# Kernel optimization log

Measured on AMD Instinct MI355X. Metric: run time of the kernel, lower is better.

Reference implementation:

```python
"""One inference step (prompt group + sample group, shared weights) of a 4-layer hybrid causal decoder trunk.

Layer i uses token mixer (i mod 2): even layers = chunked causal gMLP spatial gating (mixer A),
odd layers = multi-scale causal pooling mixer (mixer B). Every layer is followed by a gated
ConvFFN channel mixer (causal depthwise conv, width 3, on the gate branch). Pre-RMSNorm before
every sub-layer, plain residual adds, one final RMSNorm.

Inputs:
  x_prompt        (BATCH, SEQ, D_MODEL)            positions 0..SEQ-1
  x_sample        (DEC_BATCH, DEC_SEQ, D_MODEL)    positions PAST_LEN..PAST_LEN+DEC_SEQ-1
  state_pool      (N_B, DEC_BATCH, POOL_BUF, D_MODEL)  last 15 normed input rows of each pooling layer
  state_ffn_conv  (DEPTH, DEC_BATCH, CONV_W-1, D_FF)   last 2 gate up-projected rows of each ConvFFN
  weights (see setup_inputs)
Outputs (tuple):
  y_prompt            (BATCH, SEQ, D_MODEL)
  y_sample            (DEC_BATCH, DEC_SEQ, D_MODEL)
  gmlp_v_sample       (N_A, DEC_BATCH, DEC_SEQ, D_V)      normed v rows of the open chunk starting at PAST_LEN
  pool_prompt         (N_B, BATCH, POOL_BUF, D_MODEL)
  pool_sample         (N_B, DEC_BATCH, POOL_BUF, D_MODEL)
  ffn_conv_prompt     (DEPTH, BATCH, CONV_W-1, D_FF)
  ffn_conv_sample     (DEPTH, DEC_BATCH, CONV_W-1, D_FF)
"""
import jax, jax.numpy as jnp
from jax import lax

D_MODEL = 1024
BATCH = 8
SEQ = 2048
DEPTH = 4
DEC_BATCH = 128
DEC_SEQ = 4
PAST_LEN = 16384

EPS = 1e-6
N_A = (DEPTH + 1) // 2
N_B = DEPTH // 2
CHUNK = 128
D_V = 2 * D_MODEL
H_A = 8
HD_A = D_V // H_A
POOL_WINDOWS = (2, 4, 8, 16)
N_POOL_GROUPS = len(POOL_WINDOWS)
GD_B = D_MODEL // N_POOL_GROUPS
POOL_BUF = max(POOL_WINDOWS) - 1
D_FF = 2816
CONV_W = 3


def rmsnorm(x, g):
    xf = x.astype(jnp.float32)
    y = xf * lax.rsqrt(jnp.mean(xf * xf, axis=-1, keepdims=True) + EPS)
    return (y * g.astype(jnp.float32)).astype(x.dtype)


def gmlp_mixer(h, w_in, g_v, w_s, b_s, w_out):
    """Chunked causal spatial gating. h: (B,T,D); chunks start at position 0 of h (128-aligned)."""
    B, T, _ = h.shape
    z = jax.nn.gelu(jnp.einsum('btd,de->bte', h, w_in))
    u, v = jnp.split(z, 2, axis=-1)
    v = rmsnorm(v, g_v)
    n_chunks = -(-T // CHUNK)
    pad = n_chunks * CHUNK - T
    vp = jnp.pad(v, ((0, 0), (0, pad), (0, 0))).reshape(B, n_chunks, CHUNK, H_A, HD_A)
    mask = jnp.tril(jnp.ones((CHUNK, CHUNK), dtype=w_s.dtype))
    ws = w_s * mask[None]
    s = jnp.einsum('hij,bcjhe->bcihe', ws, vp) + jnp.transpose(b_s)[None, None, :, :, None]
    s = s.reshape(B, n_chunks * CHUNK, D_V)[:, :T]
    y = jnp.einsum('bte,ed->btd', u * s, w_out)
    return y, v


def pool_mixer(h, buf, start_pos, w_pool, scale):
    """Multi-scale trailing mean minus identity. h: (B,T,D); buf: (B,POOL_BUF,D) previous rows."""
    B, T, D = h.shape
    L = POOL_BUF
    hc = jnp.concatenate([buf.astype(h.dtype), h], axis=1).astype(jnp.float32)
    c = jnp.pad(jnp.cumsum(hc, axis=1), ((0, 0), (1, 0), (0, 0)))
    pos = start_pos + jnp.arange(T)
    end = c[:, L + 1:]
    means = []
    for g, w in enumerate(POOL_WINDOWS):
        sl = slice(g * GD_B, (g + 1) * GD_B)
        begin = c[:, L + 1 - w:L + 1 - w + T, sl]
        cnt = jnp.minimum(w, pos + 1).astype(jnp.float32)[None, :, None]
        means.append((end[..., sl] - begin) / cnt)
    mean = jnp.concatenate(means, axis=-1)
    p = (mean - hc[:, L:]).astype(h.dtype).reshape(B, T, N_POOL_GROUPS, GD_B)
    y = jnp.einsum('btgc,gce->btge', p, w_pool).reshape(B, T, D)
    return y * scale, hc[:, -L:].astype(h.dtype)


def conv_ffn(h, buf, w_gate, w_val, conv_w, conv_b, w_down):
    """Gated FFN with causal depthwise conv (width 3) on the gate branch before SiLU."""
    T = h.shape[1]
    a = jnp.einsum('btd,df->btf', h, w_gate)
    val = jnp.einsum('btd,df->btf', h, w_val)
    ac = jnp.concatenate([buf.astype(a.dtype), a], axis=1)
    conv = conv_b + conv_w[0] * ac[:, 0:T]
    for k in range(1, CONV_W):
        conv = conv + conv_w[k] * ac[:, k:k + T]
    y = jnp.einsum('btf,fd->btd', jax.nn.silu(conv) * val, w_down)
    return y, ac[:, -(CONV_W - 1):]


def trunk(x, start_pos, pool_bufs, conv_bufs, norm_mix, norm_ffn, norm_final,
          w_in_a, g_v_a, w_s_a, b_s_a, w_out_a, w_pool_b, scale_b,
          w_gate, w_val, conv_w, conv_b, w_down):
    v_rows, pool_new, conv_new = [], [], []
    for i in range(DEPTH):
        h = rmsnorm(x, norm_mix[i])
        j = i // 2
        if i % 2 == 0:
            y, v = gmlp_mixer(h, w_in_a[j], g_v_a[j], w_s_a[j], b_s_a[j], w_out_a[j])
            v_rows.append(v)
        else:
            y, pb = pool_mixer(h, pool_bufs[j], start_pos, w_pool_b[j], scale_b[j])
            pool_new.append(pb)
        x = x + y
        h = rmsnorm(x, norm_ffn[i])
        y, cb = conv_ffn(h, conv_bufs[i], w_gate[i], w_val[i], conv_w[i], conv_b[i], w_down[i])
        conv_new.append(cb)
        x = x + y
    return rmsnorm(x, norm_final), jnp.stack(v_rows), jnp.stack(pool_new), jnp.stack(conv_new)


def setup_inputs(seed: int = 0) -> dict:
    key = jax.random.key(seed)
    ks = jax.random.split(key, 20)
    f32 = jnp.float32
    nrm = lambda k, shape, s: jax.random.normal(k, shape, f32) * s
    return {
        "x_prompt": nrm(ks[0], (BATCH, SEQ, D_MODEL), 1.0),
        "x_sample": nrm(ks[1], (DEC_BATCH, DEC_SEQ, D_MODEL), 1.0),
        "state_pool": nrm(ks[2], (N_B, DEC_BATCH, POOL_BUF, D_MODEL), 1.0),
        "state_ffn_conv": nrm(ks[3], (DEPTH, DEC_BATCH, CONV_W - 1, D_FF), 0.5),
        "norm_mix": 1.0 + nrm(ks[4], (DEPTH, D_MODEL), 0.05),
        "norm_ffn": 1.0 + nrm(ks[5], (DEPTH, D_MODEL), 0.05),
        "norm_final": 1.0 + nrm(ks[6], (D_MODEL,), 0.05),
        "w_in_a": nrm(ks[7], (N_A, D_MODEL, 2 * D_V), D_MODEL ** -0.5),
        "g_v_a": 1.0 + nrm(ks[8], (N_A, D_V), 0.05),
        "w_s_a": nrm(ks[9], (N_A, H_A, CHUNK, CHUNK), CHUNK ** -0.5),
        "b_s_a": 1.0 + nrm(ks[10], (N_A, H_A, CHUNK), 0.05),
        "w_out_a": nrm(ks[11], (N_A, D_V, D_MODEL), D_V ** -0.5),
        "w_pool_b": nrm(ks[12], (N_B, N_POOL_GROUPS, GD_B, GD_B), GD_B ** -0.5),
        "scale_b": 1.0 + nrm(ks[13], (N_B, D_MODEL), 0.1),
        "w_gate": nrm(ks[14], (DEPTH, D_MODEL, D_FF), D_MODEL ** -0.5),
        "w_val": nrm(ks[15], (DEPTH, D_MODEL, D_FF), D_MODEL ** -0.5),
        "conv_w": nrm(ks[16], (DEPTH, CONV_W, D_FF), CONV_W ** -0.5),
        "conv_b": nrm(ks[17], (DEPTH, D_FF), 0.01),
        "w_down": nrm(ks[18], (DEPTH, D_FF, D_MODEL), D_FF ** -0.5),
    }


def reference(x_prompt, x_sample, state_pool, state_ffn_conv, norm_mix, norm_ffn, norm_final,
              w_in_a, g_v_a, w_s_a, b_s_a, w_out_a, w_pool_b, scale_b,
              w_gate, w_val, conv_w, conv_b, w_down):
    weights = (norm_mix, norm_ffn, norm_final, w_in_a, g_v_a, w_s_a, b_s_a, w_out_a,
               w_pool_b, scale_b, w_gate, w_val, conv_w, conv_b, w_down)
    pool0 = jnp.zeros((N_B, BATCH, POOL_BUF, D_MODEL), x_prompt.dtype)
    conv0 = jnp.zeros((DEPTH, BATCH, CONV_W - 1, D_FF), x_prompt.dtype)
    y_prompt, _, pool_prompt, ffn_conv_prompt = trunk(x_prompt, 0, pool0, conv0, *weights)
    y_sample, gmlp_v_sample, pool_sample, ffn_conv_sample = trunk(
        x_sample, PAST_LEN, state_pool, state_ffn_conv, *weights)
    return (y_prompt, y_sample, gmlp_v_sample, pool_prompt, pool_sample, ffn_conv_prompt, ffn_conv_sample)
```

## Files before the change

### kernel.hip

```cpp
#include <hip/hip_runtime.h>
#include <cstdio>
#include <cstdint>
namespace pg8 {
#define PG8_LAS __attribute__((address_space(3)))
typedef unsigned short bf16_t;
typedef short bf16x8 __attribute__((ext_vector_type(8)));
typedef float f32x4 __attribute__((ext_vector_type(4)));
typedef unsigned u32x4 __attribute__((ext_vector_type(4)));
constexpr int BM = 256, BK = 64, HALF = 128, HTB = HALF * BK * 2  , STAGE_BYTES = 8 * HTB, NXCD = 8, WGM = 8;

__host__ __device__ __forceinline__ int lds_byte(int r, int c) { const int st = (r >> 4) * 2 + (c >> 5), rr = r & 15, cc = c & 31, ob = rr * 64 + cc * 2; return st * 1024 + (ob ^ (((ob >> 9) & 1) << 5)); }
__host__ __device__ __forceinline__ void stage_rc(int b, int& R, int& C) { const int st = b / 1024, sb = b % 1024, swz = sb ^ (((sb >> 9) & 1) << 5); R = (st >> 1) * 16 + swz / 64; C = (st & 1) * 32 + (swz % 64) / 2; }
__host__ __device__ __forceinline__ int perm32(int rho) { const int n = rho >> 4, i = rho & 15; return 8 * (i >> 2) + 4 * n + (i & 3); }

struct Unit { int pm, pn; };
struct Gemm { const bf16_t* A; const bf16_t* Bt; int M, N, K; };

struct StaticOrder {
    int nM, nN, nwg, G, c;
    __host__ __device__ void init(int M, int N, int G_, int c_) { nM = M / BM; nN = N / BM; nwg = nM * nN; G = G_; c = c_; }
    __host__ __device__ bool next(int i, Unit& u) const {
        const long L = (long)i * G + c; if (L >= nwg) return false;
        int wgid = (int)L; { const int q = nwg / NXCD, r = nwg % NXCD, xcd = wgid % NXCD, off = wgid / NXCD; wgid = (xcd < r ? xcd * (q + 1) : r * (q + 1) + (xcd - r) * q) + off; }
        const int nig = WGM * nN, gid = wgid / nig, fm = gid * WGM, gsz = (nM - fm) < WGM ? (nM - fm) : WGM;
// ... 145 lines not shown
constexpr size_t WS_WM = 264 * MiB;
constexpr size_t WS_END = 265 * MiB;

constexpr int LDS_BYTES = 155648;
constexpr int MISC_OFF = 155648 - 256;

#define GAS __attribute__((address_space(1)))
#define LAS __attribute__((address_space(3)))
typedef unsigned short bf16;
typedef unsigned v4u __attribute__((ext_vector_type(4)));
typedef unsigned v2u __attribute__((ext_vector_type(2)));
typedef float f32x4 __attribute__((ext_vector_type(4)));
typedef float f32x2 __attribute__((ext_vector_type(2)));
typedef short bf16x8 __attribute__((ext_vector_type(8)));
typedef __bf16 bf16x2_t __attribute__((ext_vector_type(2)));
#define LDS_WAIT() asm volatile("s_waitcnt lgkmcnt(0)" ::: "memory")
#define VM_WAIT() asm volatile("s_waitcnt vmcnt(0)" ::: "memory")

__device__ __forceinline__ unsigned pk2(float lo, float hi) { f32x2 v = {lo, hi}; bf16x2_t b = __builtin_convertvector(v, bf16x2_t); return __builtin_bit_cast(unsigned, b); }
__device__ __forceinline__ float bf_lo(unsigned w) { return __builtin_bit_cast(float, w << 16); }
__device__ __forceinline__ float bf_hi(unsigned w) { return __builtin_bit_cast(float, w & 0xffff0000u); }
__device__ __forceinline__ float wave_sum(float v) {
#pragma unroll
    for (int o = 1; o < 64; o <<= 1) v += __shfl_xor(v, o);
    return v;
}
__device__ __forceinline__ float sum4(f32x4 a) { return (a.x + a.y) + (a.z + a.w); }
__device__ __forceinline__ float dot4(f32x4 a) { return (a.x * a.x + a.y * a.y) + (a.z * a.z + a.w * a.w); }
__device__ __forceinline__ float rowscale16(const float* rss, int row) {
    const f32x4 a = *(const f32x4*)(rss + (size_t)row * 4);
    return __builtin_amdgcn_rsqf(sum4(a) * (1.0f / 1024.0f) + EPS);
}
__device__ __forceinline__ float gelu_t(float x) {
    const float e = __builtin_amdgcn_exp2f(x * (-2.3022082f + -0.1029432f * x * x));
    return x * __builtin_amdgcn_rcpf(1.0f + e);
}
__device__ __forceinline__ float silu_f(float x) {
    const float e = __builtin_amdgcn_exp2f(x * -1.4426950409f);
    return x * __builtin_amdgcn_rcpf(1.0f + e);
}
template <int CTRL> __device__ __forceinline__ float dppf(float old, float src) {
    return __builtin_bit_cast(float, __builtin_amdgcn_update_dpp(__builtin_bit_cast(int, old), __builtin_bit_cast(int, src), CTRL, 0xf, 0xf, false));
}


struct EpiG1 {
    static constexpr bool PERM = true, AFTER_DRAIN = false;
    bf16* U; bf16* V; const float* rss; float* vss;
    __device__ __forceinline__ void operator()(const f32x4 (&acc)[2][2][4][2], const pg8::Unit& u, int wr, int wc, int fr, int fq) const {
        const bool isv = u.pn >= 8;
        bf16* base = isv ? V : U;
        const int col0 = (u.pn & 7) * 256 + wc * 32 + 8 * fq;
        float rrs[2][4];
#pragma unroll
        for (int ai = 0; ai < 2; ++ai)
#pragma unroll
            for (int m = 0; m < 4; ++m) rrs[ai][m] = rowscale16(rss, u.pm * 256 + ai * 128 + wr * 64 + m * 16 + fr);
#pragma unroll
        for (int ai = 0; ai < 2; ++ai)
#pragma unroll
            for (int m = 0; m < 4; ++m) {
                const int row = u.pm * 256 + ai * 128 + wr * 64 + m * 16 + fr;
                const float rr = rrs[ai][m];
                float ss = 0.f;
                bf16* rowp = base + (size_t)row * DV + col0;
#pragma unroll
                for (int bj = 0; bj < 2; ++bj) {
                    f32x4 v0 = acc[ai][bj][m][0] * rr, v1 = acc[ai][bj][m][1] * rr;
#pragma unroll
                    for (int j = 0; j < 4; ++j) { v0[j] = gelu_t(v0[j]); v1[j] = gelu_t(v1[j]); }
                    ss += dot4(v0) + dot4(v1);
                    v4u w; w.x = pk2(v0[0], v0[1]); w.y = pk2(v0[2], v0[3]); w.z = pk2(v1[0], v1[1]); w.w = pk2(v1[2], v1[3]);
                    *(v4u*)(rowp + bj * 128) = w;
                }
                if (isv) {
                    ss += __shfl_xor(ss, 16); ss += __shfl_xor(ss, 32);
                    if (fq == 0) vss[(size_t)row * 32 + (u.pn - 8) * 4 + wc] = ss;
                }
            }
    }
};

struct EpiRes {
    static constexpr bool PERM = false, AFTER_DRAIN = false;
    float* X; bf16* XB; float* rss_out; float* xh; int dry; LAS float* red;
    __device__ __forceinline__ void operator()(const f32x4 (&acc)[2][2][4][2], const pg8::Unit& u, int wr, int wc, int fr, int fq) const {
        if (dry) return;
        const int col0 = u.pn * 256 + wc * 32 + 4 * fq;
#pragma unroll
        for (int ai = 0; ai < 2; ++ai)
#pragma unroll
            for (int m = 0; m < 4; ++m) {
                const int row = u.pm * 256 + ai * 128 + wr * 64 + m * 16 + fr;
                float* xr = X + (size_t)row * DM + col0; bf16* br = XB + (size_t)row * DM + col0;
                float ss = 0.f;
                const bool hal = xh != nullptr && (row & 255) >= 241 && u.pm < 63;
                float* hr = xh + ((size_t)(u.pm + 1) * 15 + ((row & 255) - 241)) * DM + col0;
#pragma unroll
                for (int bj = 0; bj < 2; ++bj)
#pragma unroll
                    for (int n = 0; n < 2; ++n) {
                        const int o = bj * 128 + n * 16;
                        f32x4 x = *(const f32x4*)(xr + o); x += acc[ai][bj][m][n];
                        *(f32x4*)(xr + o) = x; ss += dot4(x);
                        v2u w; w.x = pk2(x[0], x[1]); w.y = pk2(x[2], x[3]); *(v2u*)(br + o) = w;
                        if (hal) *(f32x4*)(hr + o) = x;
                    }
                ss += __shfl_xor(ss, 16); ss += __shfl_xor(ss, 32);
                if (fq == 0) red[(ai * 128 + wr * 64 + m * 16 + fr) * 4 + wc] = ss;
            }
        LDS_WAIT(); __builtin_amdgcn_s_barrier(); asm volatile("" ::: "memory");
        const int t = (wr * 4 + wc) * 64 + fq * 16 + fr;
        if (t < 256) { const f32x4 v = *(const LAS f32x4*)(red + t * 4); rss_out[(size_t)(u.pm * 256 + t) * 4 + u.pn] = sum4(v); }
    }
};

struct EpiGate {
    static constexpr bool PERM = true, AFTER_DRAIN = false;
    unsigned char* ws; float* out; const float* rss; const float* cw; const float* cb; const float* state; int layer;
    __device__ __forceinline__ void operator()(const f32x4 (&acc)[2][2][4][2], const pg8::Unit& u, int wr, int wc, int fr, int fq) const {
        bf16* GT = (bf16*)(ws + WS_GT); float* tail = (float*)(ws + WS_TAIL); float* head = (float*)(ws + WS_HEAD);
        float* out_cp = out + O_CP + (size_t)layer * 8 * 2 * DFF; float* out_cs = out + O_CS + (size_t)layer * 128 * 2 * DFF;
        const int f0 = u.pn * 128 + wc * 32 + 8 * fq;
        f32x4 w0[2], w1[2], w2[2], bb[2];
#pragma unroll
        for (int n = 0; n < 2; ++n) { w0[n] = *(const f32x4*)(cw + f0 + 4 * n); w1[n] = *(const f32x4*)(cw + DFF + f0 + 4 * n); w2[n] = *(const f32x4*)(cw + 2 * DFF + f0 + 4 * n); bb[n] = *(const f32x4*)(cb + f0 + 4 * n); }
        const bool prompt = u.pm < 64;
#pragma unroll
        for (int ai = 0; ai < 2; ++ai) {
            float rrs[4];
#pragma unroll
            for (int m = 0; m < 4; ++m) rrs[m] = rowscale16(rss, u.pm * 256 + ai * 128 + wr * 64 + m * 16 + fr);
            f32x4 prev[2];
            prev[0] = (f32x4){0.f, 0.f, 0.f, 0.f}; prev[1] = prev[0];
#pragma unroll
            for (int m = 0; m < 4; ++m) {
                const int row = u.pm * 256 + ai * 128 + wr * 64 + m * 16 + fr;
                f32x4 a[2], v[2], g[2];
#pragma unroll
                for (int n = 0; n < 2; ++n) {
                    a[n] = acc[ai][0][m][n] * rrs[m]; v[n] = acc[ai][1][m][n] * rrs[m];
                    f32x4 a1, a2;
                    if (prompt) {
#pragma unroll
                        for (int k = 0; k < 4; ++k) {
                            const float t1 = dppf<0x121>(0.f, prev[n][k]), t2 = dppf<0x122>(0.f, prev[n][k]);
                            a1[k] = dppf<0x111>(t1, a[n][k]);
                            a2[k] = dppf<0x112>(t2, a[n][k]);
                        }
                    } else {
                        const int bs = (row - MP) >> 2, t = fr & 3;
                        const float* s0p = state + ((size_t)bs * 2 + 0) * DFF + f0 + 4 * n;
                        const f32x4 s0 = *(const f32x4*)s0p, s1 = *(const f32x4*)(s0p + DFF);
#pragma unroll
                        for (int k = 0; k < 4; ++k) {
                            const float x1 = dppf<0x111>(0.f, a[n][k]), x2 = dppf<0x112>(0.f, a[n][k]);
                            a1[k] = (t == 0) ? s1[k] : x1;
                            a2[k] = (t == 0) ? s0[k] : ((t == 1) ? s1[k] : x2);
                        }
                    }
                    const f32x4 cv = bb[n] + w0[n] * a2 + w1[n] * a1 + w2[n] * a[n];
#pragma unroll
                    for (int k = 0; k < 4; ++k) g[n][k] = silu_f(cv[k]) * v[n][k];
                    prev[n] = a[n];
                }
                v4u w; w.x = pk2(g[0][0], g[0][1]); w.y = pk2(g[0][2], g[0][3]); w.z = pk2(g[1][0], g[1][1]); w.w = pk2(g[1][2], g[1][3]);
                *(v4u*)(GT + (size_t)row * DFF + f0) = w;
                if (prompt) {
                    const int G = row >> 6;
                    if (m == 0 && fr < 2) { float* hp = head + ((size_t)G * 4 + fr) * DFF + f0; *(f32x4*)hp = a[0]; *(f32x4*)(hp + 4) = a[1]; *(f32x4*)(hp + 2 * DFF) = v[0]; *(f32x4*)(hp + 2 * DFF + 4) = v[1]; }
                    if (m == 3 && fr >= 14) {
                        float* tp = tail + ((size_t)G * 2 + (fr - 14)) * DFF + f0; *(f32x4*)tp = a[0]; *(f32x4*)(tp + 4) = a[1];
                        if ((row & (SEQ - 1)) >= SEQ - 2) { float* op = out_cp + ((size_t)(row >> 11) * 2 + (fr - 14)) * DFF + f0; *(f32x4*)op = a[0]; *(f32x4*)(op + 4) = a[1]; }
                    }
                } else {
                    const int t = fr & 3;
                    if (t >= 2) { float* op = out_cs + ((size_t)((row - MP) >> 2) * 2 + (t - 2)) * DFF + f0; *(f32x4*)op = a[0]; *(f32x4*)(op + 4) = a[1]; }
                }
            }
        }
    }
};
#define XB_TMO      128
#define XB_XCNT(j)  (256  + 64 * (j))
#define XB_XSUB(j)  (1280 + 64 * (j))
#define XB_XGEN(j)  (2304 + 64 * (j))
#define XB_TOP      3328
#define XB_TOPGEN   3392
#define XCD_BAR_WORDS 3456
#define XB_SPIN_CAP (1u << 18)
// ... 19 lines not shown
    unsigned sum, cnt, mine, sp = 0u;
    for (;;) {
        sum = 0u; cnt = 0u; mine = 0u;
#pragma unroll
        for (unsigned j = 0; j < 16; ++j) { const unsigned c = xb_ld(&bar[XB_XCNT(j)]); sum += c; cnt += (c > 0u) ? 1u : 0u; mine = (j == x) ? c : mine; }
        if (sum == G) break;
        __builtin_amdgcn_s_sleep(1);
        if ((++sp & 255u) == 0u) { if (xb_ld(&bar[XB_TMO])) break; if (sp > XB_SPIN_CAP) { atomicAdd(&bar[XB_TMO], 1u); break; } }
    }
    nloc = mine > 0u ? mine : 1u; nx = cnt > 0u ? cnt : 1u;
}

__device__ __forceinline__ void xcd_barrier(const XcdBarrier& b) {
    asm volatile("s_waitcnt vmcnt(0)" ::: "memory");
    __syncthreads();
    if (threadIdx.x == 0) {
        unsigned* bar = b.bar;
        __builtin_amdgcn_s_waitcnt(0);
        unsigned nloc = b.st[0], nx = b.st[1];
        if (nloc == 0u) { xcd_barrier_complete(bar, b.x, nloc, nx); b.st[0] = nloc; b.st[1] = nx; }
        const unsigned old = xb_add(&bar[XB_XSUB(b.x)], 1u);
        const unsigned gen = old / nloc;
        if (old + 1u == (gen + 1u) * nloc) {
            __builtin_amdgcn_fence(__ATOMIC_RELEASE, "agent");
            asm volatile("s_waitcnt vmcnt(0)" ::: "memory");
            const unsigned og = xb_add(&bar[XB_TOP], 1u);
            const unsigned tg = og / nx;
            if (og + 1u == (tg + 1u) * nx) xb_add(&bar[XB_TOPGEN], 1u);
            else XB_SPIN(xb_ld(&bar[XB_TOPGEN]) == tg, bar);
            __builtin_amdgcn_fence(__ATOMIC_ACQUIRE, "agent");
            xb_add(&bar[XB_XGEN(b.x)], 1u);
            asm volatile("s_waitcnt vmcnt(0)" ::: "memory");
        } else {
            XB_SPIN(xb_ld(&bar[XB_XGEN(b.x)]) == gen, bar);
            __builtin_amdgcn_fence(__ATOMIC_ACQUIRE, "agent");
            asm volatile("s_waitcnt vmcnt(0)" ::: "memory");
        }
    }
    __syncthreads();
}

struct Args { const float* in[19]; float* out; unsigned char* ws; int ph_lo, ph_hi, use_bar, pad; };
enum { I_XP = 0, I_XS, I_SPOOL, I_SCONV, I_NMIX, I_NFFN, I_NFIN, I_WIN, I_GV, I_WS, I_BS, I_WOUT, I_WPOOL, I_SCALE, I_WGATE, I_WVAL, I_CW, I_CB, I_WDOWN };

__device__ __forceinline__ void transpose_item(const float* W, int ldw, int K, bf16* WT, int wt_row0, const float* gk, LAS float* scr, int kb, int nb, int lane) {
    const int k0 = 64 * kb, n0 = 32 * nb;
#pragma unroll 8
    for (int i = 0; i < 32; ++i) { const int kk = 2 * i + (lane >> 5); scr[kk * 33 + (lane & 31)] = W[(size_t)(k0 + kk) * ldw + n0 + (lane & 31)]; }
    LDS_WAIT(); asm volatile("" ::: "memory");
    const int c = lane & 7;
    float g[8];
#pragma unroll
    for (int t = 0; t < 8; ++t) g[t] = gk ? gk[k0 + 8 * c + t] : 1.0f;
#pragma unroll
    for (int j = 0; j < 4; ++j) { const int n = (lane >> 3) + 8 * j; const LAS float* s = scr + (8 * c) * 33 + n;
        v4u o; o.x = pk2(s[0 * 33] * g[0], s[1 * 33] * g[1]); o.y = pk2(s[2 * 33] * g[2], s[3 * 33] * g[3]); o.z = pk2(s[4 * 33] * g[4], s[5 * 33] * g[5]); o.w = pk2(s[6 * 33] * g[6], s[7 * 33] * g[7]);
        *(v4u*)(WT + (size_t)(wt_row0 + n) * K + k0 + 8 * c) = o; }
    LDS_WAIT(); asm volatile("" ::: "memory");
}

__device__ __forceinline__ void phase_prologue(const Args& A, LAS unsigned char* lds, int G) {
    int tid_ = threadIdx.x; asm volatile("" : "+v"(tid_)); const int tid = tid_, lane = tid & 63, wave = __builtin_amdgcn_readfirstlane(tid >> 6);
    LAS float* scr = (LAS float*)(lds + wave * 16384);
    const int gw = blockIdx.x * NWAVES + wave, NGW = G * NWAVES;
    bf16* WIN = (bf16*)(A.ws + WS_WIN); bf16* WOUT = (bf16*)(A.ws + WS_WOUT); bf16* WGV = (bf16*)(A.ws + WS_WGV); bf16* WDN = (bf16*)(A.ws + WS_WDN); bf16* WPL = (bf16*)(A.ws + WS_WPL);
    constexpr int N_IN = 2 * 2048, N_OUT = 2 * 1024, N_GV = 4 * 2816, N_DN = 4 * 1408, N_PL = 8 * 32, NITEMS = N_IN + N_OUT + N_GV + N_DN + N_PL;
    for (int it = gw; it < NITEMS; it += NGW) {
        int r = it;
        if (r < N_IN) { const int j = r / 2048; r %= 2048; const int kb = r / 128, nb = r % 128;
            transpose_item(A.in[I_WIN] + (size_t)j * DM * NIN, NIN, DM, WIN + (size_t)j * NIN * DM, 32 * nb, A.in[I_NMIX] + (2 * j) * DM, scr, kb, nb, lane); continue; }
        r -= N_IN;
        if (r < N_OUT) { const int j = r / 1024; r %= 1024; const int kb = r / 32, nb = r % 32;
            transpose_item(A.in[I_WOUT] + (size_t)j * DV * DM, DM, DV, WOUT + (size_t)j * DM * DV, 32 * nb, nullptr, scr, kb, nb, lane); continue; }
        r -= N_OUT;
        if (r < N_GV) { const int i = r / 2816; r %= 2816; const int isval = r / 1408; r %= 1408; const int kb = r / 88, nb = r % 88; const int f0 = 32 * nb;
            transpose_item((isval ? A.in[I_WVAL] : A.in[I_WGATE]) + (size_t)i * DM * DFF, DFF, DM, WGV + (size_t)i * NGV * DM, 256 * (f0 >> 7) + 128 * isval + (f0 & 127), A.in[I_NFFN] + i * DM, scr, kb, nb, lane); continue; }
        r -= N_GV;
        if (r < N_DN) { const int i = r / 1408; r %= 1408; const int kb = r / 32, nb = r % 32;
            transpose_item(A.in[I_WDOWN] + (size_t)i * DFF * DM, DM, DFF, WDN + (size_t)i * DM * DFF, 32 * nb, nullptr, scr, kb, nb, lane); continue; }
        r -= N_DN;
        { const int jg = r / 32; r %= 32; const int kb = r / 8, nb = r % 8;
            transpose_item(A.in[I_WPOOL] + (size_t)jg * 65536, 256, 256, WPL + (size_t)jg * 65536, 32 * nb, nullptr, scr, kb, nb, lane); }
    }
    float* X = A.out + O_Y; bf16* XB = (bf16*)(A.ws + WS_XB); float* rss0 = (float*)(A.ws + WS_RSS0);
    for (int m = gw; m < MT; m += NGW) {
        const float* src = m < MP ? A.in[I_XP] + (size_t)m * DM : A.in[I_XS] + (size_t)(m - MP) * DM;
        f32x4 v[4]; float ss[4];
#pragma unroll
        for (int j = 0; j < 4; ++j) { v[j] = *(const f32x4*)(src + 256 * j + 4 * lane); ss[j] = wave_sum(dot4(v[j])); }
#pragma unroll
        for (int j = 0; j < 4; ++j) { *(f32x4*)(X + (size_t)m * DM + 256 * j + 4 * lane) = v[j]; v2u w; w.x = pk2(v[j][0], v[j][1]); w.y = pk2(v[j][2], v[j][3]); *(v2u*)(XB + (size_t)m * DM + 256 * j + 4 * lane) = w; }
        if (lane == 0) *(f32x4*)(rss0 + (size_t)m * 4) = (f32x4){ss[0], ss[1], ss[2], ss[3]};
    }
    { const float* wsa = A.in[I_WS]; bf16* wm = (bf16*)(A.ws + WS_WM);
      for (int idx = blockIdx.x * 512 + tid; idx < 2 * 2 * 8 * 16384; idx += G * 512) { const int j = idx & 127, i = (idx >> 7) & 127, h = (idx >> 14) & 7, var = (idx >> 17) & 1, l = idx >> 18;
          const float* wh = wsa + ((size_t)l * 8 + h) * 16384; float w;
          if (var == 0) w = (j <= i) ? wh[i * 128 + j] : 0.f;
          else w = ((i >> 2) == (j >> 2) && (j & 3) <= (i & 3)) ? wh[(i & 3) * 128 + (j & 3)] : 0.f;
          wm[idx] = (bf16)(pk2(w, 0.f) & 0xffffu); } }
    { const f32x4* sp = (const f32x4*)A.in[I_SPOOL]; f32x4* op = (f32x4*)(A.out + O_PS);
      const size_t tot = (size_t)256 * 2816, stride = (size_t)G * 512;
      for (size_t i = (size_t)blockIdx.x * 512 + tid; i < tot; i += stride) { const size_t jb = i / 2816, r = i % 2816; op[jb * 3840 + r] = sp[jb * 3840 + 1024 + r]; } }
}

__device__ __forceinline__ unsigned vs_off(unsigned row, unsigned ch) { return 256u * row + 16u * (ch ^ (((row & 3u) << 2) | ((row >> 2) & 3u))); }
typedef short v4i16_t __attribute__((ext_vector_type(4)));
__device__ __forceinline__ void phase_spatial(const Args& A, LAS unsigned char* lds, int G, int jl, int dry) {
    int tid_ = threadIdx.x; asm volatile("" : "+v"(tid_)); const int tid = tid_, lane = tid & 63, wave = __builtin_amdgcn_readfirstlane(tid >> 6), fr = lane & 15, fq = lane >> 4;
    LAS unsigned char* VS = lds;
    LAS bf16* WM = (LAS bf16*)(lds + 65536);
    LAS float* RV = (LAS float*)(lds + 65536 + 34816);
    bf16* U = (bf16*)(A.ws + WS_U); const bf16* V = (const bf16*)(A.ws + WS_V); const float* vss = (const float*)(A.ws + WS_VSS);
    const bf16* wmp = (const bf16*)(A.ws + WS_WM) + (size_t)jl * 2 * 8 * 16384;
    const float* bsv = A.in[I_BS] + jl * 8 * 128; const float* gv = A.in[I_GV] + jl * DV;
    float* ogv = A.out + O_GV + (size_t)jl * MS * DV;
    const unsigned tq = (lane & 15) >> 2, tp = lane & 3;
    for (int item = blockIdx.x; item < 132 * 8; item += G) {
        const int c = item >> 3, h = item & 7, R0 = 128 * c; const bool sample = c >= 128;
        if (tid < 128) { const f32x4* p = (const f32x4*)(vss + (size_t)(R0 + tid) * 32); float s = 0.f;
#pragma unroll
            for (int q = 0; q < 8; ++q) s += sum4(p[q]);
            RV[tid] = __builtin_amdgcn_rsqf(s * (1.0f / 2048.0f) + EPS); }
#pragma unroll
        for (int it = 0; it < 8; ++it) { const int idx = tid + 512 * it, j = idx >> 5, c16 = idx & 31;
            const v4u v = *(const v4u*)(V + (size_t)(R0 + j) * DV + 256 * h + 8 * c16);
            *(LAS v4u*)(VS + (c16 >> 4) * 32768 + vs_off(j, c16 & 15)) = v; }
        __syncthreads();
        const bf16* wh = wmp + ((size_t)(sample ? 8 : 0) + h) * 16384;
#pragma unroll
        for (int it = 0; it < 4; ++it) { const int idx = tid + 512 * it, i = idx >> 4, j8 = (idx & 15) * 8;
            const v4u w = *(const v4u*)(wh + i * 128 + j8);
            const f32x4 ra = *(const LAS f32x4*)(RV + j8), rb = *(const LAS f32x4*)(RV + j8 + 4);
            v4u o; o.x = pk2(bf_lo(w.x) * ra[0], bf_hi(w.x) * ra[1]); o.y = pk2(bf_lo(w.y) * ra[2], bf_hi(w.y) * ra[3]);
            o.z = pk2(bf_lo(w.z) * rb[0], bf_hi(w.z) * rb[1]); o.w = pk2(bf_lo(w.w) * rb[2], bf_hi(w.w) * rb[3]);
            *(LAS v4u*)(WM + i * 136 + j8) = o; }
        __syncthreads();
        f32x4 acc[8][2];
#pragma unroll
        for (int rb = 0; rb < 8; ++rb) { acc[rb][0] = (f32x4){0.f, 0.f, 0.f, 0.f}; acc[rb][1] = (f32x4){0.f, 0.f, 0.f, 0.f}; }
        LAS unsigned char* vsub = VS + (wave >> 2) * 32768;
#pragma unroll
        for (int ks = 0; ks < 4; ++ks) {
            bf16x8 bfr[2];
#pragma unroll
            for (int cb = 0; cb < 2; ++cb) {
                const unsigned r0 = 32 * ks + 8 * fq + tq, ch = 4 * (wave & 3) + tp;
                const v4i16_t lo = __builtin_amdgcn_ds_read_tr16_b64_v4i16((LAS v4i16_t*)(vsub + vs_off(r0, ch) + 8 * cb));
                const v4i16_t hi = __builtin_amdgcn_ds_read_tr16_b64_v4i16((LAS v4i16_t*)(vsub + vs_off(r0 + 4, ch) + 8 * cb));
                bfr[cb] = (bf16x8){lo[0], lo[1], lo[2], lo[3], hi[0], hi[1], hi[2], hi[3]};
            }
#pragma unroll
            for (int rb = 0; rb < 8; ++rb) { const bf16x8 afr = *(const LAS bf16x8*)(WM + (16 * rb + fr) * 136 + 32 * ks + 8 * fq);
                acc[rb][0] = __builtin_amdgcn_mfma_f32_16x16x32_bf16(bfr[0], afr, acc[rb][0], 0, 0, 0);
                acc[rb][1] = __builtin_amdgcn_mfma_f32_16x16x32_bf16(bfr[1], afr, acc[rb][1], 0, 0, 0); }
        }
        const int e = 256 * h + 32 * wave + 8 * fq;
        const f32x4 g0 = *(const f32x4*)(gv + e), g1 = *(const f32x4*)(gv + e + 4);
#pragma unroll
        for (int rb = 0; rb < 8; ++rb) { const int i = 16 * rb + fr, row = R0 + i; const float bi = bsv[h * 128 + (sample ? (i & 3) : i)];
            bf16* up = U + (size_t)row * DV + e; const v4u uu = *(const v4u*)up;
            const f32x4 s0 = g0 * acc[rb][0] + bi, s1 = g1 * acc[rb][1] + bi;
            v4u w; w.x = pk2(bf_lo(uu.x) * s0[0], bf_hi(uu.x) * s0[1]); w.y = pk2(bf_lo(uu.y) * s0[2], bf_hi(uu.y) * s0[3]);
            w.z = pk2(bf_lo(uu.z) * s1[0], bf_hi(uu.z) * s1[1]); w.w = pk2(bf_lo(uu.w) * s1[2], bf_hi(uu.w) * s1[3]);
            if (!dry) *(v4u*)up = w; }
        if (sample && !dry) {
            for (int idx = tid; idx < 4096; idx += 512) { const int j = idx >> 5, e8 = (idx & 31) * 8; const int ee = 256 * h + e8;
                const v4u v = *(const v4u*)(V + (size_t)(R0 + j) * DV + ee); const float rv = RV[j];
                const f32x4 ga = *(const f32x4*)(gv + ee), gb = *(const f32x4*)(gv + ee + 4);
                float* o = ogv + (size_t)(R0 - MP + j) * DV + ee;
                *(f32x4*)o = (f32x4){bf_lo(v.x) * rv * ga[0], bf_hi(v.x) * rv * ga[1], bf_lo(v.y) * rv * ga[2], bf_hi(v.y) * rv * ga[3]};
                *(f32x4*)(o + 4) = (f32x4){bf_lo(v.z) * rv * gb[0], bf_hi(v.z) * rv * gb[1], bf_lo(v.w) * rv * gb[2], bf_hi(v.w) * rv * gb[3]}; }
        }
        __syncthreads();
    }
}

__device__ __forceinline__ void phase_fixup(const Args& A, int G, int layer) {
    const float* tail = (const float*)(A.ws + WS_TAIL); const float* head = (const float*)(A.ws + WS_HEAD); bf16* GT = (bf16*)(A.ws + WS_GT);
    const float* cw = A.in[I_CW] + (size_t)layer * 3 * DFF; const float* cb = A.in[I_CB] + (size_t)layer * DFF;
    const int tot = 256 * 2 * 704;
    for (int idx = blockIdx.x * 512 + threadIdx.x; idx < tot; idx += G * 512) {
        const int Gr = idx / 1408, rem = idx % 1408, r = rem / 704, f = 4 * (rem % 704);
        if ((Gr & 31) == 0) continue;
        const f32x4 t0 = *(const f32x4*)(tail + ((size_t)(Gr - 1) * 2 + 0) * DFF + f), t1 = *(const f32x4*)(tail + ((size_t)(Gr - 1) * 2 + 1) * DFF + f);
        const f32x4 h0 = *(const f32x4*)(head + ((size_t)Gr * 4 + 0) * DFF + f), h1 = *(const f32x4*)(head + ((size_t)Gr * 4 + 1) * DFF + f);
        const f32x4 vv = *(const f32x4*)(head + ((size_t)Gr * 4 + 2 + r) * DFF + f);
        const f32x4 w0 = *(const f32x4*)(cw + f), w1 = *(const f32x4*)(cw + DFF + f), w2 = *(const f32x4*)(cw + 2 * DFF + f), bb = *(const f32x4*)(cb + f);
        const f32x4 cv = r == 0 ? bb + w0 * t0 + w1 * t1 + w2 * h0 : bb + w0 * t1 + w1 * h0 + w2 * h1;
        v2u w; w.x = pk2(silu_f(cv[0]) * vv[0], silu_f(cv[1]) * vv[1]); w.y = pk2(silu_f(cv[2]) * vv[2], silu_f(cv[3]) * vv[3]);
        *(v2u*)(GT + (size_t)(64 * Gr + r) * DFF + f) = w;
    }
}

__device__ __forceinline__ void phase_pool(const Args& A, LAS unsigned char* lds, int G, int layer, const float* rss_in, float* rss_out, int dry) {
    int tid_ = threadIdx.x; asm volatile("" : "+v"(tid_)); const int tid = tid_, lane = tid & 63, wave = __builtin_amdgcn_readfirstlane(tid >> 6), fr = lane & 15, fq = lane >> 4;
    const int jl = layer >> 1;
    LAS bf16* P = (LAS bf16*)lds;
    LAS float* RR = (LAS float*)(lds + 143616);
    LAS float* RED = (LAS float*)(lds + 143616 + 1280);
    float* X = A.out + O_Y; bf16* XB = (bf16*)(A.ws + WS_XB); const float* XH = (const float*)(A.ws + WS_XH);
    const float* gain = A.in[I_NMIX] + (size_t)layer * DM; const float* scale = A.in[I_SCALE] + (size_t)jl * DM;
    const float* spool = A.in[I_SPOOL] + (size_t)jl * 128 * 15 * DM;
    float* opp = A.out + O_PP + (size_t)jl * 8 * 15 * DM; float* ops = A.out + O_PS + (size_t)jl * 128 * 15 * DM;
    for (int item = blockIdx.x; item < 256; item += G) {
        const int slot = item >> 2, g = item & 3, W = 2 << g, R0 = 256 * slot;
        const bool seq_start = (slot & 7) == 0, seq_end = (slot & 7) == 7;
        const bf16* wp = (const bf16*)(A.ws + WS_WPL) + ((size_t)jl * 4 + g) * 65536;
        bf16x8 bfr[2][8];
#pragma unroll
        for (int cb = 0; cb < 2; ++cb)
#pragma unroll
            for (int ks = 0; ks < 8; ++ks) bfr[cb][ks] = *(const bf16x8*)(wp + (size_t)(32 * wave + 8 * (fr >> 2) + 4 * cb + (fr & 3)) * 256 + 32 * ks + 8 * fq);
        if (tid < 279) { float v;
            if (tid < 271) { const int local = tid - 15; v = (local >= 0 || !seq_start) ? rowscale16(rss_in, R0 + local) : 0.f; }
            else v = rowscale16(rss_in, MP + 8 * slot + (tid - 271));
            RR[tid] = v; }
        __syncthreads();
        const int ch = 256 * g + 4 * lane;
        const f32x4 gain4 = *(const f32x4*)(gain + ch);
        const float invW = 1.0f / (float)W;
        {
            const int r0 = 32 * wave;
            const float* xc = X + (size_t)R0 * DM + ch; const float* xhc = XH + (size_t)slot * 15 * DM + ch;
#define HROW(local) (((local) >= 0 ? *(const f32x4*)(xc + (ptrdiff_t)(local) * DM) : (seq_start ? (f32x4){0.f, 0.f, 0.f, 0.f} : *(const f32x4*)(xhc + (ptrdiff_t)((local) + 15) * DM))) * RR[(local) + 15] * gain4)
            f32x4 s = {0.f, 0.f, 0.f, 0.f};
            for (int rr = r0 - (W - 1); rr < r0; ++rr) s += HROW(rr);
#pragma unroll 8
            for (int rr = r0; rr < r0 + 32; ++rr) {
                const f32x4 a = HROW(rr); s += a;
                const int t = (R0 + rr) & (SEQ - 1); const float inv = (t + 1 < W) ? 1.0f / (float)(t + 1) : invW;
                const f32x4 pv = s * inv - a;
                v2u w; w.x = pk2(pv[0], pv[1]); w.y = pk2(pv[2], pv[3]);
                *(LAS v2u*)(P + rr * 264 + 4 * lane) = w;
                if (seq_end && rr >= 241 && !dry) *(f32x4*)(opp + ((size_t)(slot >> 3) * 15 + (rr - 241)) * DM + ch) = a;
                const int rb = rr - W + 1;
                s -= HROW(rb);
            }
#undef HROW
        }
        {
            const int srow = wave, b = 2 * slot + (srow >> 2), t = srow & 3, grow = MP + 8 * slot + srow;
            f32x4 s = {0.f, 0.f, 0.f, 0.f}, a0 = s;
            for (int d = 0; d < W; ++d) { const int k = t - d; f32x4 v;
                if (k >= 0) v = *(const f32x4*)(X + (size_t)(grow - d) * DM + ch) * RR[271 + srow - d] * gain4;
                else v = *(const f32x4*)(spool + ((size_t)b * 15 + (15 + k)) * DM + ch);
                if (d == 0) a0 = v;
                s += v; }
            const f32x4 pv = s * invW - a0;
            v2u w; w.x = pk2(pv[0], pv[1]); w.y = pk2(pv[2], pv[3]);
            *(LAS v2u*)(P + (256 + srow) * 264 + 4 * lane) = w;
            *(LAS v2u*)(P + (264 + srow) * 264 + 4 * lane) = (v2u){0u, 0u};
            if (!dry) *(f32x4*)(ops + ((size_t)b * 15 + 11 + t) * DM + ch) = a0;
        }
        __syncthreads();
        const int ce = 256 * g + 32 * wave + 8 * fq;
        const f32x4 sc0 = *(const f32x4*)(scale + ce), sc1 = *(const f32x4*)(scale + ce + 4);
#pragma unroll 2
        for (int rb = 0; rb < 17; ++rb) {
            f32x4 acc0 = {0.f, 0.f, 0.f, 0.f}, acc1 = acc0;
#pragma unroll
            for (int ks = 0; ks < 8; ++ks) { const bf16x8 afr = *(const LAS bf16x8*)(P + (16 * rb + fr) * 264 + 32 * ks + 8 * fq);
                acc0 = __builtin_amdgcn_mfma_f32_16x16x32_bf16(bfr[0][ks], afr, acc0, 0, 0, 0);
                acc1 = __builtin_amdgcn_mfma_f32_16x16x32_bf16(bfr[1][ks], afr, acc1, 0, 0, 0); }
            const int lrow = 16 * rb + fr; const bool valid = lrow < 264;
            const int grow = lrow < 256 ? R0 + lrow : (valid ? MP + 8 * slot + (lrow - 256) : 0);
            float* xp = X + (size_t)grow * DM + ce;
            f32x4 x0 = *(const f32x4*)xp, x1 = *(const f32x4*)(xp + 4);
            x0 += acc0 * sc0; x1 += acc1 * sc1;
            float ss = dot4(x0) + dot4(x1);
            ss += __shfl_xor(ss, 16); ss += __shfl_xor(ss, 32);
            if (valid && !dry) { *(f32x4*)xp = x0; *(f32x4*)(xp + 4) = x1;
                v4u w; w.x = pk2(x0[0], x0[1]); w.y = pk2(x0[2], x0[3]); w.z = pk2(x1[0], x1[1]); w.w = pk2(x1[2], x1[3]);
                *(v4u*)(XB + (size_t)grow * DM + ce) = w; }
            if (fq == 0) RED[lrow * 8 + wave] = ss;
        }
        __syncthreads();
        if (tid < 264 && !dry) { const int grow = tid < 256 ? R0 + tid : MP + 8 * slot + (tid - 256);
            const LAS f32x4* rp = (const LAS f32x4*)(RED + tid * 8); const float s = sum4(rp[0]) + sum4(rp[1]);
            rss_out[(size_t)grow * 4 + g] = s; }
        __syncthreads();
    }
}

__device__ __forceinline__ void phase_final(const Args& A, int G) {
    int tid_ = threadIdx.x; asm volatile("" : "+v"(tid_)); const int tid = tid_, lane = tid & 63, wave = __builtin_amdgcn_readfirstlane(tid >> 6);
    float* X = A.out + O_Y; const float* gf = A.in[I_NFIN];
    for (int m = blockIdx.x * NWAVES + wave; m < MT; m += G * NWAVES) {
        f32x4 v[4]; float s = 0.f;
#pragma unroll
        for (int j = 0; j < 4; ++j) { v[j] = *(const f32x4*)(X + (size_t)m * DM + 256 * j + 4 * lane); s += dot4(v[j]); }
        const float rr = __builtin_amdgcn_rsqf(wave_sum(s) * (1.0f / 1024.0f) + EPS);
#pragma unroll
        for (int j = 0; j < 4; ++j) { const f32x4 gg = *(const f32x4*)(gf + 256 * j + 4 * lane); *(f32x4*)(X + (size_t)m * DM + 256 * j + 4 * lane) = v[j] * rr * gg; }
    }
}

enum { T_PRO = 0, T_G1, T_SP, T_G3, T_G5, T_FX, T_G6, T_PL, T_FIN };
#ifndef PHASE_MASK
#define PHASE_MASK 255
#endif
#ifndef PROBE_TYPE
#define PROBE_TYPE -1
#endif
#ifndef N_LAUNCH_SPLIT
#define N_LAUNCH_SPLIT 0
#endif

__global__ void __launch_bounds__(NWAVES * 64, 2) fwd_kernel(Args args) {
    extern __shared__ __attribute__((aligned(16))) unsigned char lds_raw[];
    LAS unsigned char* lds = (LAS unsigned char*)lds_raw;
    volatile LAS unsigned* MISC = (volatile LAS unsigned*)(lds + MISC_OFF);
    const int tid = threadIdx.x, G = gridDim.x;
    if (tid < 64) MISC[tid] = 0u;
    __syncthreads();
    unsigned* barw = (unsigned*)(args.ws + WS_CTL) + 1024;
    XcdBarrier bar; bar.bar = barw; bar.x = 0; bar.st = nullptr;
    if (args.use_bar) bar = xcd_barrier_post(barw, MISC + 8);

#pragma nounroll
    for (int ph = args.ph_lo; ph < args.ph_hi; ++ph) {
        float* X = args.out + O_Y; bf16* XB = (bf16*)(args.ws + WS_XB);
        float* rss0 = (float*)(args.ws + WS_RSS0); float* rss1 = (float*)(args.ws + WS_RSS1);
        bf16* U = (bf16*)(args.ws + WS_U); bf16* V = (bf16*)(args.ws + WS_V); bf16* GT = (bf16*)(args.ws + WS_GT);
        int type, layer;
        if (ph == 0) { type = T_PRO; layer = 0; }
        else if (ph == NPHASE - 1) { type = T_FIN; layer = 0; }
        else { const int q = ph - 1, lp = q / 10, r = q % 10;
            if (r < 6) { layer = 2 * lp; type = T_G1 + r; }
            else { layer = 2 * lp + 1; type = r == 6 ? T_PL : (r == 7 ? T_G5 : (r == 8 ? T_FX : T_G6)); } }
        const int jl = layer >> 1;
        const int nrep = (type == PROBE_TYPE) ? 2 : 1;
        for (int rep = 0; rep < nrep; ++rep) {
        const int dry = rep + 1 < nrep;
        if (type == T_PRO && (PHASE_MASK & 1)) phase_prologue(args, lds, G);
        else if (type == T_G1 && (PHASE_MASK & 2)) {
            pg8::Gemm g{XB, (const bf16*)(args.ws + WS_WIN) + (size_t)jl * NIN * DM, MT, NIN, DM}; pg8::StaticOrder S; S.init(MT, NIN, G, (int)blockIdx.x);
            EpiG1 E{U, V, rss0, (float*)(args.ws + WS_VSS)};
            pg8::gemm_phase<EpiG1, pg8::StaticOrder, true, true>(lds, g, S, E);
        }
        else if (type == T_SP && (PHASE_MASK & 4)) phase_spatial(args, lds, G, jl, dry);
        else if ((type == T_G3 || type == T_G6) && (PHASE_MASK & 8)) {
            const bool g3 = type == T_G3;
            pg8::Gemm g{g3 ? U : GT, g3 ? (const bf16*)(args.ws + WS_WOUT) + (size_t)jl * DM * DV : (const bf16*)(args.ws + WS_WDN) + (size_t)layer * DM * DFF, MT, DM, g3 ? DV : DFF};
            pg8::StaticOrder S; S.init(MT, DM, G, (int)blockIdx.x);
            EpiRes E{X, XB, g3 ? rss1 : rss0, (!g3 && (layer & 1) == 0) ? (float*)(args.ws + WS_XH) : nullptr, dry, (LAS float*)(lds + 131072)};
            pg8::gemm_phase<EpiRes, pg8::StaticOrder, true, true>(lds, g, S, E);
        }
        else if (type == T_G5 && (PHASE_MASK & 16)) {
            pg8::Gemm g{XB, (const bf16*)(args.ws + WS_WGV) + (size_t)layer * NGV * DM, MT, NGV, DM}; pg8::StaticOrder S; S.init(MT, NGV, G, (int)blockIdx.x);
            EpiGate E{args.ws, args.out, rss1, args.in[I_CW] + (size_t)layer * 3 * DFF, args.in[I_CB] + (size_t)layer * DFF, args.in[I_SCONV] + (size_t)layer * 128 * 2 * DFF, layer};
            pg8::gemm_phase<EpiGate, pg8::StaticOrder, true, true>(lds, g, S, E);
        }
        else if (type == T_FX && (PHASE_MASK & 32)) phase_fixup(args, G, layer);
        else if (type == T_PL && (PHASE_MASK & 64)) phase_pool(args, lds, G, layer, rss0, rss1, dry);
        else if (PHASE_MASK & 128) phase_final(args, G);
        }
        if (ph + 1 < args.ph_hi) { xcd_barrier(bar);
#ifdef PROBE_BAR2
            xcd_barrier(bar);
#endif
        }
    }
}

extern "C" void kernel_launch(void* const* d_in, const int* in_sizes, int n_in, void* d_out, int out_size, void* d_ws, size_t ws_size, hipStream_t stream) {
    static int grid = 0;
    if (grid == 0) {
        if (n_in != 19 || (size_t)out_size != O_END || ws_size < WS_END) { fprintf(stderr, "kernel_launch: unexpected shapes: n_in %d out %d ws %zu (need %zu); nothing launched\n", n_in, out_size, ws_size, (size_t)WS_END); grid = -1; return; }
        int dev = 0, cus = 0, per_cu = 0;
        if (hipGetDevice(&dev) != hipSuccess || hipDeviceGetAttribute(&cus, hipDeviceAttributeMultiprocessorCount, dev) != hipSuccess) { grid = -1; return; }
        if (hipFuncSetAttribute((const void*)fwd_kernel, hipFuncAttributeMaxDynamicSharedMemorySize, LDS_BYTES) != hipSuccess) { fprintf(stderr, "kernel_launch: hipFuncSetAttribute failed\n"); grid = -1; return; }
        if (hipOccupancyMaxActiveBlocksPerMultiprocessor(&per_cu, (const void*)fwd_kernel, NWAVES * 64, LDS_BYTES) != hipSuccess || per_cu < 1) { fprintf(stderr, "kernel_launch: occupancy query says %d blocks per CU\n", per_cu); (void)hipGetLastError(); grid = -1; return; }
        grid = cus;
    }
    if (grid < 0) return;
    (void)hipMemsetAsync((char*)d_ws + WS_CTL, 0, CTL_ZERO_BYTES, stream);
    Args a{};
    for (int i = 0; i < 19; ++i) a.in[i] = (const float*)d_in[i];
    a.out = (float*)d_out; a.ws = (unsigned char*)d_ws;
#if N_LAUNCH_SPLIT
    for (int ph = 0; ph < NPHASE; ++ph) { a.ph_lo = ph; a.ph_hi = ph + 1; a.use_bar = 0; hipLaunchKernelGGL(fwd_kernel, dim3(grid), dim3(NWAVES * 64), LDS_BYTES, stream, a); }
#else
    a.ph_lo = 0; a.ph_hi = NPHASE; a.use_bar = 1;
    void* kargs[] = {&a};
    hipError_t e = hipLaunchCooperativeKernel((const void*)fwd_kernel, dim3(grid), dim3(NWAVES * 64), kargs, LDS_BYTES, stream);
    if (e != hipSuccess) fprintf(stderr, "kernel_launch: cooperative launch failed: %s (grid %d)\n", hipGetErrorString(e), grid);
#endif
}
```

Measured before the change: 2.509 ms.

## Keep residual stream only in bf16, dropping the fp32 copy

The fp32 residual buffer X is removed. All residual adds in the GEMM epilogue, the pooling phase and the final norm now read and write only the bf16 copy XB, and the halo buffer becomes bf16. The epilogue switches to permuted accumulator layout so each lane handles 8 contiguous columns with 128-bit loads and stores. This roughly halves residual-stream memory traffic per layer, but the repeated bf16 rounding of the residual accumulates error across layers and may exceed tolerance.

```diff
diff --git a/kernel.hip b/kernel.hip
--- a/kernel.hip
+++ b/kernel.hip
@@ -251,30 +251,30 @@
 };
 
 struct EpiRes {
-    static constexpr bool PERM = false, AFTER_DRAIN = false;
-    float* X; bf16* XB; float* rss_out; float* xh; int dry; LAS float* red;
+    static constexpr bool PERM = true, AFTER_DRAIN = false;
+    bf16* XB; float* rss_out; bf16* xh; int dry; LAS float* red;
     __device__ __forceinline__ void operator()(const f32x4 (&acc)[2][2][4][2], const pg8::Unit& u, int wr, int wc, int fr, int fq) const {
         if (dry) return;
-        const int col0 = u.pn * 256 + wc * 32 + 4 * fq;
+        const int col0 = u.pn * 256 + wc * 32 + 8 * fq;
 #pragma unroll
         for (int ai = 0; ai < 2; ++ai)
 #pragma unroll
             for (int m = 0; m < 4; ++m) {
                 const int row = u.pm * 256 + ai * 128 + wr * 64 + m * 16 + fr;
-                float* xr = X + (size_t)row * DM + col0; bf16* br = XB + (size_t)row * DM + col0;
+                bf16* br = XB + (size_t)row * DM + col0;
                 float ss = 0.f;
                 const bool hal = xh != nullptr && (row & 255) >= 241 && u.pm < 63;
-                float* hr = xh + ((size_t)(u.pm + 1) * 15 + ((row & 255) - 241)) * DM + col0;
-#pragma unroll
-                for (int bj = 0; bj < 2; ++bj)
-#pragma unroll
-                    for (int n = 0; n < 2; ++n) {
-                        const int o = bj * 128 + n * 16;
-                        f32x4 x = *(const f32x4*)(xr + o); x += acc[ai][bj][m][n];
-                        *(f32x4*)(xr + o) = x; ss += dot4(x);
-                        v2u w; w.x = pk2(x[0], x[1]); w.y = pk2(x[2], x[3]); *(v2u*)(br + o) = w;
-                        if (hal) *(f32x4*)(hr + o) = x;
-                    }
+                bf16* hr = xh + ((size_t)(u.pm + 1) * 15 + ((row & 255) - 241)) * DM + col0;
+#pragma unroll
+                for (int bj = 0; bj < 2; ++bj) {
+                    const v4u xo = *(const v4u*)(br + bj * 128);
+                    f32x4 x0 = {bf_lo(xo.x), bf_hi(xo.x), bf_lo(xo.y), bf_hi(xo.y)}, x1 = {bf_lo(xo.z), bf_hi(xo.z), bf_lo(xo.w), bf_hi(xo.w)};
+                    x0 += acc[ai][bj][m][0]; x1 += acc[ai][bj][m][1];
+                    ss += dot4(x0) + dot4(x1);
+                    v4u w; w.x = pk2(x0[0], x0[1]); w.y = pk2(x0[2], x0[3]); w.z = pk2(x1[0], x1[1]); w.w = pk2(x1[2], x1[3]);
+                    *(v4u*)(br + bj * 128) = w;
+                    if (hal) *(v4u*)(hr + bj * 128) = w;
+                }
                 ss += __shfl_xor(ss, 16); ss += __shfl_xor(ss, 32);
                 if (fq == 0) red[(ai * 128 + wr * 64 + m * 16 + fr) * 4 + wc] = ss;
             }
@@ -460,14 +460,14 @@
         { const int jg = r / 32; r %= 32; const int kb = r / 8, nb = r % 8;
             transpose_item(A.in[I_WPOOL] + (size_t)jg * 65536, 256, 256, WPL + (size_t)jg * 65536, 32 * nb, nullptr, scr, kb, nb, lane); }
     }
-    float* X = A.out + O_Y; bf16* XB = (bf16*)(A.ws + WS_XB); float* rss0 = (float*)(A.ws + WS_RSS0);
+    bf16* XB = (bf16*)(A.ws + WS_XB); float* rss0 = (float*)(A.ws + WS_RSS0);
     for (int m = gw; m < MT; m += NGW) {
         const float* src = m < MP ? A.in[I_XP] + (size_t)m * DM : A.in[I_XS] + (size_t)(m - MP) * DM;
         f32x4 v[4]; float ss[4];
 #pragma unroll
         for (int j = 0; j < 4; ++j) { v[j] = *(const f32x4*)(src + 256 * j + 4 * lane); ss[j] = wave_sum(dot4(v[j])); }
 #pragma unroll
-        for (int j = 0; j < 4; ++j) { *(f32x4*)(X + (size_t)m * DM + 256 * j + 4 * lane) = v[j]; v2u w; w.x = pk2(v[j][0], v[j][1]); w.y = pk2(v[j][2], v[j][3]); *(v2u*)(XB + (size_t)m * DM + 256 * j + 4 * lane) = w; }
+        for (int j = 0; j < 4; ++j) { v2u w; w.x = pk2(v[j][0], v[j][1]); w.y = pk2(v[j][2], v[j][3]); *(v2u*)(XB + (size_t)m * DM + 256 * j + 4 * lane) = w; }
         if (lane == 0) *(f32x4*)(rss0 + (size_t)m * 4) = (f32x4){ss[0], ss[1], ss[2], ss[3]};
     }
     { const float* wsa = A.in[I_WS]; bf16* wm = (bf16*)(A.ws + WS_WM);
@@ -576,7 +576,7 @@
     LAS bf16* P = (LAS bf16*)lds;
     LAS float* RR = (LAS float*)(lds + 143616);
     LAS float* RED = (LAS float*)(lds + 143616 + 1280);
-    float* X = A.out + O_Y; bf16* XB = (bf16*)(A.ws + WS_XB); const float* XH = (const float*)(A.ws + WS_XH);
+    bf16* XB = (bf16*)(A.ws + WS_XB); const bf16* XH = (const bf16*)(A.ws + WS_XH);
     const float* gain = A.in[I_NMIX] + (size_t)layer * DM; const float* scale = A.in[I_SCALE] + (size_t)jl * DM;
     const float* spool = A.in[I_SPOOL] + (size_t)jl * 128 * 15 * DM;
     float* opp = A.out + O_PP + (size_t)jl * 8 * 15 * DM; float* ops = A.out + O_PS + (size_t)jl * 128 * 15 * DM;
@@ -599,8 +599,9 @@
         const float invW = 1.0f / (float)W;
         {
             const int r0 = 32 * wave;
-            const float* xc = X + (size_t)R0 * DM + ch; const float* xhc = XH + (size_t)slot * 15 * DM + ch;
-#define HROW(local) (((local) >= 0 ? *(const f32x4*)(xc + (ptrdiff_t)(local) * DM) : (seq_start ? (f32x4){0.f, 0.f, 0.f, 0.f} : *(const f32x4*)(xhc + (ptrdiff_t)((local) + 15) * DM))) * RR[(local) + 15] * gain4)
+            const bf16* xc = XB + (size_t)R0 * DM + ch; const bf16* xhc = XH + (size_t)slot * 15 * DM + ch;
+#define LDX4(p) ({ const v2u q_ = *(const v2u*)(p); (f32x4){bf_lo(q_.x), bf_hi(q_.x), bf_lo(q_.y), bf_hi(q_.y)}; })
+#define HROW(local) (((local) >= 0 ? LDX4(xc + (ptrdiff_t)(local) * DM) : (seq_start ? (f32x4){0.f, 0.f, 0.f, 0.f} : LDX4(xhc + (ptrdiff_t)((local) + 15) * DM))) * RR[(local) + 15] * gain4)
             f32x4 s = {0.f, 0.f, 0.f, 0.f};
             for (int rr = r0 - (W - 1); rr < r0; ++rr) s += HROW(rr);
 #pragma unroll 8
@@ -620,7 +621,7 @@
             const int srow = wave, b = 2 * slot + (srow >> 2), t = srow & 3, grow = MP + 8 * slot + srow;
             f32x4 s = {0.f, 0.f, 0.f, 0.f}, a0 = s;
             for (int d = 0; d < W; ++d) { const int k = t - d; f32x4 v;
-                if (k >= 0) v = *(const f32x4*)(X + (size_t)(grow - d) * DM + ch) * RR[271 + srow - d] * gain4;
+                if (k >= 0) v = LDX4(XB + (size_t)(grow - d) * DM + ch) * RR[271 + srow - d] * gain4;
                 else v = *(const f32x4*)(spool + ((size_t)b * 15 + (15 + k)) * DM + ch);
                 if (d == 0) a0 = v;
                 s += v; }
@@ -642,14 +643,13 @@
                 acc1 = __builtin_amdgcn_mfma_f32_16x16x32_bf16(bfr[1][ks], afr, acc1, 0, 0, 0); }
             const int lrow = 16 * rb + fr; const bool valid = lrow < 264;
             const int grow = lrow < 256 ? R0 + lrow : (valid ? MP + 8 * slot + (lrow - 256) : 0);
-            float* xp = X + (size_t)grow * DM + ce;
-            f32x4 x0 = *(const f32x4*)xp, x1 = *(const f32x4*)(xp + 4);
+            bf16* xp = XB + (size_t)grow * DM + ce;
+            const v4u xo = *(const v4u*)xp;
+            f32x4 x0 = {bf_lo(xo.x), bf_hi(xo.x), bf_lo(xo.y), bf_hi(xo.y)}, x1 = {bf_lo(xo.z), bf_hi(xo.z), bf_lo(xo.w), bf_hi(xo.w)};
             x0 += acc0 * sc0; x1 += acc1 * sc1;
             float ss = dot4(x0) + dot4(x1);
             ss += __shfl_xor(ss, 16); ss += __shfl_xor(ss, 32);
-            if (valid && !dry) { *(f32x4*)xp = x0; *(f32x4*)(xp + 4) = x1;
-                v4u w; w.x = pk2(x0[0], x0[1]); w.y = pk2(x0[2], x0[3]); w.z = pk2(x1[0], x1[1]); w.w = pk2(x1[2], x1[3]);
-                *(v4u*)(XB + (size_t)grow * DM + ce) = w; }
+            if (valid && !dry) { v4u w; w.x = pk2(x0[0], x0[1]); w.y = pk2(x0[2], x0[3]); w.z = pk2(x1[0], x1[1]); w.w = pk2(x1[2], x1[3]); *(v4u*)xp = w; }
             if (fq == 0) RED[lrow * 8 + wave] = ss;
         }
         __syncthreads();
@@ -662,14 +662,17 @@
 
 __device__ __forceinline__ void phase_final(const Args& A, int G) {
     int tid_ = threadIdx.x; asm volatile("" : "+v"(tid_)); const int tid = tid_, lane = tid & 63, wave = __builtin_amdgcn_readfirstlane(tid >> 6);
-    float* X = A.out + O_Y; const float* gf = A.in[I_NFIN];
+    float* Y = A.out + O_Y; const bf16* XB = (const bf16*)(A.ws + WS_XB); const float* gf = A.in[I_NFIN];
     for (int m = blockIdx.x * NWAVES + wave; m < MT; m += G * NWAVES) {
         f32x4 v[4]; float s = 0.f;
 #pragma unroll
-        for (int j = 0; j < 4; ++j) { v[j] = *(const f32x4*)(X + (size_t)m * DM + 256 * j + 4 * lane); s += dot4(v[j]); }
+        for (int j = 0; j < 2; ++j) { const v4u q = *(const v4u*)(XB + (size_t)m * DM + 512 * j + 8 * lane);
+            v[2 * j] = (f32x4){bf_lo(q.x), bf_hi(q.x), bf_lo(q.y), bf_hi(q.y)}; v[2 * j + 1] = (f32x4){bf_lo(q.z), bf_hi(q.z), bf_lo(q.w), bf_hi(q.w)};
+            s += dot4(v[2 * j]) + dot4(v[2 * j + 1]); }
         const float rr = __builtin_amdgcn_rsqf(wave_sum(s) * (1.0f / 1024.0f) + EPS);
 #pragma unroll
-        for (int j = 0; j < 4; ++j) { const f32x4 gg = *(const f32x4*)(gf + 256 * j + 4 * lane); *(f32x4*)(X + (size_t)m * DM + 256 * j + 4 * lane) = v[j] * rr * gg; }
+        for (int j = 0; j < 2; ++j) { const float* gp = gf + 512 * j + 8 * lane; float* yp = Y + (size_t)m * DM + 512 * j + 8 * lane;
+            *(f32x4*)yp = v[2 * j] * rr * *(const f32x4*)gp; *(f32x4*)(yp + 4) = v[2 * j + 1] * rr * *(const f32x4*)(gp + 4); }
     }
 }
 
@@ -697,7 +700,7 @@
 
 #pragma nounroll
     for (int ph = args.ph_lo; ph < args.ph_hi; ++ph) {
-        float* X = args.out + O_Y; bf16* XB = (bf16*)(args.ws + WS_XB);
+        bf16* XB = (bf16*)(args.ws + WS_XB);
         float* rss0 = (float*)(args.ws + WS_RSS0); float* rss1 = (float*)(args.ws + WS_RSS1);
         bf16* U = (bf16*)(args.ws + WS_U); bf16* V = (bf16*)(args.ws + WS_V); bf16* GT = (bf16*)(args.ws + WS_GT);
         int type, layer;
@@ -721,7 +724,7 @@
             const bool g3 = type == T_G3;
             pg8::Gemm g{g3 ? U : GT, g3 ? (const bf16*)(args.ws + WS_WOUT) + (size_t)jl * DM * DV : (const bf16*)(args.ws + WS_WDN) + (size_t)layer * DM * DFF, MT, DM, g3 ? DV : DFF};
             pg8::StaticOrder S; S.init(MT, DM, G, (int)blockIdx.x);
-            EpiRes E{X, XB, g3 ? rss1 : rss0, (!g3 && (layer & 1) == 0) ? (float*)(args.ws + WS_XH) : nullptr, dry, (LAS float*)(lds + 131072)};
+            EpiRes E{XB, g3 ? rss1 : rss0, (!g3 && (layer & 1) == 0) ? (bf16*)(args.ws + WS_XH) : nullptr, dry, (LAS float*)(lds + 131072)};
             pg8::gemm_phase<EpiRes, pg8::StaticOrder, true, true>(lds, g, S, E);
         }
         else if (type == T_G5 && (PHASE_MASK & 16)) {
```

Result: faster. 2.220 ms (-11.5%).
